# Kernel optimization log

Measured on AMD Instinct MI355X. Metric: run time of the kernel, lower is better.

## Reference

```python
import math
import jax, jax.numpy as jnp
from jax import lax

D_MODEL = 1024
BATCH = 32
SEQ = 256
DEPTH = 4
DEC_BATCH = 8
DEC_SEQ = 4096
PAST_LEN = 256

GRID_W = 64
N_EVEN = (DEPTH + 1) // 2
N_ODD = DEPTH // 2
A_WIDTH = D_MODEL // 2
A_GROUPS = 4
A_CH = A_WIDTH // A_GROUPS
CHUNK = 128
B_WIDTH = D_MODEL // 2
HYENA_ORDER = 2
FILTER_BANDS = 16
FILTER_EMB = 2 * FILTER_BANDS + 1
FILTER_HIDDEN = 64
IN_EVEN = 2 * A_WIDTH + (HYENA_ORDER + 1) * B_WIDTH
MIX_EVEN = A_WIDTH + B_WIDTH
MLA_HEADS = 8
Q_RANK = D_MODEL // 2
KV_RANK = D_MODEL // 4
NOPE_DIM = 128
ROPE_DIM = 64
V_DIM = 128
QK_DIM = NOPE_DIM + ROPE_DIM
ROPE_BASE = 10000.0
Q_BLOCK = 128
D_FF = ((8 * D_MODEL // 3 + 127) // 128) * 128
EPS = 1e-6


def rmsnorm(x, g):
    xf = x.astype(jnp.float32)
    y = xf * lax.rsqrt(jnp.mean(xf * xf, axis=-1, keepdims=True) + EPS)
    return (y * g.astype(jnp.float32)).astype(x.dtype)


def dwconv3(x, w, b):
    xp = jnp.pad(x, ((0, 0), (1, 1), (0, 0)))
    return xp[:, :-2] * w[0] + xp[:, 1:-1] * w[1] + xp[:, 2:] * w[2] + b


def adaln(cond, w, b):
    m = jax.nn.silu(cond) @ w + b
    return jnp.split(m[:, None, :], 6, axis=-1)


def axial_rope(x, seq_len):
    rows = seq_len // GRID_W
    row = jnp.repeat(jnp.arange(rows), GRID_W)
    col = jnp.tile(jnp.arange(GRID_W), rows)
    half = ROPE_DIM // 2
    inv = 1.0 / (ROPE_BASE ** (jnp.arange(0, half, 2, dtype=jnp.float32) / half))

    def rot(xa, pos):
        ang = pos.astype(jnp.float32)[:, None] * inv[None]
        cos = jnp.cos(ang)[None, :, None, :]
        sin = jnp.sin(ang)[None, :, None, :]
        x1, x2 = jnp.split(xa.astype(jnp.float32), 2, axis=-1)
        return jnp.concatenate([x1 * cos - x2 * sin, x2 * cos + x1 * sin], axis=-1)

    xr, xc = jnp.split(x, 2, axis=-1)
    return jnp.concatenate([rot(xr, row), rot(xc, col)], axis=-1).astype(x.dtype)


def rope_heads(x, seq_len):
    return jnp.concatenate([x[..., :NOPE_DIM], axial_rope(x[..., NOPE_DIM:], seq_len)], axis=-1)


def hyena_filters(L, w1, b1, w2, b2, w3, freq, decay):
    f32 = jnp.float32
    t = jnp.arange(L, dtype=f32)
    tn = t / L
    bands = jnp.arange(1, FILTER_BANDS + 1, dtype=f32)
    ang = (2.0 * math.pi) * tn[:, None] * bands[None]
    z = jnp.concatenate([tn[:, None], jnp.sin(ang), jnp.cos(ang)], axis=-1)
    fr = freq.astype(f32)
    h = jnp.sin(fr * (z @ w1.astype(f32) + b1.astype(f32)))
    h = jnp.sin(fr * (h @ w2.astype(f32) + b2.astype(f32)))
    h = (h @ w3.astype(f32)).reshape(L, HYENA_ORDER, B_WIDTH)
    dist = jnp.abs(t - L // 2) / L
    h = h * jnp.exp(-jnp.abs(decay.astype(f32))[None] * dist[:, None, None])
    return h / (jnp.sum(jnp.abs(h), axis=0, keepdims=True) + EPS)


def long_conv(u, h, d):
    L = u.shape[1]
    n = 2 * L
    y = jnp.fft.irfft(jnp.fft.rfft(u, n=n, axis=1) * jnp.fft.rfft(h, n=n, axis=0)[None], n=n, axis=1)
    return y[:, L // 2: L // 2 + L] + u * d.astype(jnp.float32)


def even_mixer(h, P, i):
    B, L, _ = h.shape
    p = h @ P['mix_w_in'][i]
    u, v = jnp.split(jax.nn.gelu(p[..., :2 * A_WIDTH]), 2, axis=-1)
    v = v.reshape(B, L // CHUNK, CHUNK, A_GROUPS, A_CH)
    s = jnp.einsum('gpq,bnqgc->bnpgc', P['sgu_w'][i], v) + P['sgu_b'][i].T[None, None, :, :, None]
    a_out = u * s.reshape(B, L, A_WIDTH)
    xb = dwconv3(p[..., 2 * A_WIDTH:], P['hy_conv_w'][i], P['hy_conv_b'][i]).astype(jnp.float32)
    vb, x1, x2 = jnp.split(xb, 3, axis=-1)
    filt = hyena_filters(L, P['hy_f_w1'][i], P['hy_f_b1'][i], P['hy_f_w2'][i], P['hy_f_b2'][i],
                         P['hy_f_w3'][i], P['hy_f_freq'][i], P['hy_decay'][i])
    d = P['hy_d'][i]
    z = x1 * long_conv(vb, filt[:, 0], d[0])
    z = x2 * long_conv(z, filt[:, 1], d[1])
    return jnp.concatenate([a_out, z.astype(h.dtype)], axis=-1) @ P['mix_w_out'][i]


def mla_queries(h, P, j):
    B, L, _ = h.shape
    q = (rmsnorm(h @ P['mla_w_dq'][j], P['mla_q_norm'][j]) @ P['mla_w_uq'][j]).reshape(B, L, MLA_HEADS, QK_DIM)
    return rmsnorm(q, P['mla_q_head_norm'][j])


def mla_compress(h, P, j):
    dkv = h @ P['mla_w_dkv'][j]
    return rmsnorm(dkv[..., :KV_RANK], P['mla_kv_norm'][j]), dkv[..., KV_RANK:]


def mla_expand(ckv, krope, P, j):
    B, L, _ = ckv.shape
    kv = (ckv @ P['mla_w_ukv'][j]).reshape(B, L, MLA_HEADS, NOPE_DIM + V_DIM)
    k = jnp.concatenate([kv[..., :NOPE_DIM],
                         jnp.broadcast_to(krope[:, :, None, :], (B, L, MLA_HEADS, ROPE_DIM))], axis=-1)
    return rmsnorm(k, P['mla_k_head_norm'][j]), kv[..., NOPE_DIM:]


def block_attention(q, k, v):
    B, Lq, H, Dk = q.shape
    nb = Lq // Q_BLOCK
    scale = 1.0 / math.sqrt(Dk)
    qb = q.reshape(B, nb, Q_BLOCK, H, Dk).transpose(1, 0, 2, 3, 4)

    def one(qblk):
        s = jnp.einsum('bqhd,bkhd->bhqk', qblk, k).astype(jnp.float32) * scale
        pr = jax.nn.softmax(s, axis=-1)
        return jnp.einsum('bhqk,bkhd->bqhd', pr.astype(v.dtype), v)

    out = lax.map(one, qb)
    return out.transpose(1, 0, 2, 3, 4).reshape(B, Lq, H * v.shape[-1])


def conv_ffn(h, P, l):
    up = dwconv3(h @ P['ffn_w_up'][l], P['ffn_conv_w'][l], P['ffn_conv_b'][l])
    g, u = jnp.split(up, 2, axis=-1)
    return (jax.nn.silu(g) * u) @ P['ffn_w_down'][l]


def trunk(x, cond, P, ctx_cache):
    B, L, _ = x.shape
    latent = ctx_cache is not None
    new_ckv = []
    new_kr = []
    for l in range(DEPTH):
        sh1, sc1, g1, sh2, sc2, g2 = adaln(cond, P['ada_w'][l], P['ada_b'][l])
        h = rmsnorm(x, P['norm_g'][l, 0]) * (1.0 + sc1) + sh1
        if l % 2 == 0:
            out = even_mixer(h, P, l // 2)
        else:
            j = l // 2
            q = mla_queries(h, P, j)
            ckv, kr = mla_compress(h, P, j)
            k, v = mla_expand(ckv, kr, P, j)
            if latent:
                q = rope_heads(q, L)
                k = rope_heads(k, L)
                kc, vc = mla_expand(ctx_cache[0][:, j], ctx_cache[1][:, j], P, j)
                k = jnp.concatenate([k, kc], axis=1)
                v = jnp.concatenate([v, vc], axis=1)
            else:
                new_ckv.append(ckv)
                new_kr.append(kr)
            out = block_attention(q, k, v) @ P['mla_w_o'][j]
        x = x + g1 * out
        h = rmsnorm(x, P['norm_g'][l, 1]) * (1.0 + sc2) + sh2
        x = x + g2 * conv_ffn(h, P, l)
    return x, new_ckv, new_kr


def setup_inputs(seed: int = 0) -> dict:
    key = jax.random.key(seed)
    ks = iter(jax.random.split(key, 64))

    def nrm(shape, scale):
        return jax.random.normal(next(ks), shape, jnp.float32) * scale

    def gain(shape):
        return 1.0 + nrm(shape, 0.05)

    D = D_MODEL
    return {
        'x_prompt': nrm((BATCH, SEQ, D), 1.0),
        'x_sample': nrm((DEC_BATCH, DEC_SEQ, D), 1.0),
        'cache_ckv': nrm((DEC_BATCH, N_ODD, PAST_LEN, KV_RANK), 1.0),
        'cache_krope': nrm((DEC_BATCH, N_ODD, PAST_LEN, ROPE_DIM), 1.0),
        'c': nrm((DEC_BATCH, D), 1.0),
        'c_ctx': nrm((D,), 1.0),
        'ada_w': nrm((DEPTH, D, 6 * D), 0.5 * D ** -0.5),
        'ada_b': nrm((DEPTH, 6 * D), 0.02),
        'norm_g': gain((DEPTH, 2, D)),
        'mix_w_in': nrm((N_EVEN, D, IN_EVEN), D ** -0.5),
        'sgu_w': nrm((N_EVEN, A_GROUPS, CHUNK, CHUNK), CHUNK ** -0.5),
        'sgu_b': nrm((N_EVEN, A_GROUPS, CHUNK), 0.02),
        'hy_conv_w': nrm((N_EVEN, 3, (HYENA_ORDER + 1) * B_WIDTH), 3 ** -0.5),
        'hy_conv_b': nrm((N_EVEN, (HYENA_ORDER + 1) * B_WIDTH), 0.02),
        'hy_f_w1': nrm((N_EVEN, FILTER_EMB, FILTER_HIDDEN), FILTER_EMB ** -0.5),
        'hy_f_b1': nrm((N_EVEN, FILTER_HIDDEN), 0.02),
        'hy_f_w2': nrm((N_EVEN, FILTER_HIDDEN, FILTER_HIDDEN), FILTER_HIDDEN ** -0.5),
        'hy_f_b2': nrm((N_EVEN, FILTER_HIDDEN), 0.02),
        'hy_f_w3': nrm((N_EVEN, FILTER_HIDDEN, HYENA_ORDER * B_WIDTH), FILTER_HIDDEN ** -0.5),
        'hy_f_freq': 1.0 + nrm((N_EVEN, FILTER_HIDDEN), 0.1),
        'hy_decay': jax.random.uniform(next(ks), (N_EVEN, HYENA_ORDER, B_WIDTH), jnp.float32, 3.0, 15.0),
        'hy_d': nrm((N_EVEN, HYENA_ORDER, B_WIDTH), 0.1),
        'mix_w_out': nrm((N_EVEN, MIX_EVEN, D), MIX_EVEN ** -0.5),
        'mla_w_dq': nrm((N_ODD, D, Q_RANK), D ** -0.5),
        'mla_q_norm': gain((N_ODD, Q_RANK)),
        'mla_w_uq': nrm((N_ODD, Q_RANK, MLA_HEADS * QK_DIM), Q_RANK ** -0.5),
        'mla_w_dkv': nrm((N_ODD, D, KV_RANK + ROPE_DIM), D ** -0.5),
        'mla_kv_norm': gain((N_ODD, KV_RANK)),
        'mla_w_ukv': nrm((N_ODD, KV_RANK, MLA_HEADS * (NOPE_DIM + V_DIM)), KV_RANK ** -0.5),
        'mla_q_head_norm': gain((N_ODD, QK_DIM)),
        'mla_k_head_norm': gain((N_ODD, QK_DIM)),
        'mla_w_o': nrm((N_ODD, MLA_HEADS * V_DIM, D), (MLA_HEADS * V_DIM) ** -0.5),
        'ffn_w_up': nrm((DEPTH, D, 2 * D_FF), D ** -0.5),
        'ffn_conv_w': nrm((DEPTH, 3, 2 * D_FF), 3 ** -0.5),
        'ffn_conv_b': nrm((DEPTH, 2 * D_FF), 0.02),
        'ffn_w_down': nrm((DEPTH, D_FF, D), D_FF ** -0.5),
    }


def reference(x_prompt, x_sample, cache_ckv, cache_krope, c, c_ctx,
              ada_w, ada_b, norm_g,
              mix_w_in, sgu_w, sgu_b, hy_conv_w, hy_conv_b,
              hy_f_w1, hy_f_b1, hy_f_w2, hy_f_b2, hy_f_w3, hy_f_freq, hy_decay, hy_d, mix_w_out,
              mla_w_dq, mla_q_norm, mla_w_uq, mla_w_dkv, mla_kv_norm, mla_w_ukv,
              mla_q_head_norm, mla_k_head_norm, mla_w_o,
              ffn_w_up, ffn_conv_w, ffn_conv_b, ffn_w_down):
    P = {
        'ada_w': ada_w, 'ada_b': ada_b, 'norm_g': norm_g,
        'mix_w_in': mix_w_in, 'sgu_w': sgu_w, 'sgu_b': sgu_b,
        'hy_conv_w': hy_conv_w, 'hy_conv_b': hy_conv_b,
        'hy_f_w1': hy_f_w1, 'hy_f_b1': hy_f_b1, 'hy_f_w2': hy_f_w2, 'hy_f_b2': hy_f_b2,
        'hy_f_w3': hy_f_w3, 'hy_f_freq': hy_f_freq, 'hy_decay': hy_decay, 'hy_d': hy_d,
        'mix_w_out': mix_w_out,
        'mla_w_dq': mla_w_dq, 'mla_q_norm': mla_q_norm, 'mla_w_uq': mla_w_uq,
        'mla_w_dkv': mla_w_dkv, 'mla_kv_norm': mla_kv_norm, 'mla_w_ukv': mla_w_ukv,
        'mla_q_head_norm': mla_q_head_norm, 'mla_k_head_norm': mla_k_head_norm, 'mla_w_o': mla_w_o,
        'ffn_w_up': ffn_w_up, 'ffn_conv_w': ffn_conv_w, 'ffn_conv_b': ffn_conv_b, 'ffn_w_down': ffn_w_down,
    }
    y_prompt, ckv_list, kr_list = trunk(x_prompt, c_ctx[None, :], P, None)
    new_cache_ckv = jnp.stack(ckv_list, axis=1)
    new_cache_krope = jnp.stack(kr_list, axis=1)
# ... rest of the reference not shown
```

## Files before the change

kernel.hip:

```cpp
#include <hip/hip_runtime.h>
#include <hip/hip_cooperative_groups.h>
#include <cstdio>
namespace cg = cooperative_groups;

typedef unsigned short u16;
using bf16x8 = __attribute__((ext_vector_type(8))) short;
using f32x4 = __attribute__((ext_vector_type(4))) float;
using f32x16 = __attribute__((ext_vector_type(16))) float;
#define DI __device__ __forceinline__

constexpr int T = 40960;
constexpr int TP = 8192;
constexpr int TK = 43008;
constexpr float EPS = 1e-6f;
constexpr size_t LDS_BYTES = 139264;

constexpr size_t OFF_WMIXIN = 0;
constexpr size_t OFF_WMIXOUT = OFF_WMIXIN + (size_t)2 * 2560 * 1024 * 2;
constexpr size_t OFF_WDQKV = OFF_WMIXOUT + (size_t)2 * 1024 * 1024 * 2;
constexpr size_t OFF_WUQ = OFF_WDQKV + (size_t)2 * 1024 * 1024 * 2;
constexpr size_t OFF_WUKV = OFF_WUQ + (size_t)2 * 1536 * 512 * 2;
constexpr size_t OFF_WO = OFF_WUKV + (size_t)2 * 2048 * 256 * 2;
constexpr size_t OFF_WSGU = OFF_WO + (size_t)2 * 1024 * 1024 * 2;
constexpr size_t OFF_WUP = OFF_WSGU + (size_t)2 * 4 * 128 * 128 * 2;
// ... 282 lines not shown
  float* red = w3s + 512;
  float* nrm = red + 512;
  float* hbuf = nrm + 8;
  const float* H2 = (const float*)(p.ws() + OFF_H2);
  u16* FILT = (u16*)(p.ws() + OFF_FILT);
  for (int u = blockIdx.x; u < 512; u += gridDim.x) {
    const int kind = (u >> 7) & 1, i = u >> 8, cg8 = (u & 127) * 8;
    const int L = kind ? 4096 : 256, tbase = kind ? 256 : 0;
    __syncthreads();
    { const int j = tid >> 3, cc = tid & 7; w3s[j * 8 + cc] = p.in(18)[((size_t)i * 64 + j) * 1024 + cg8 + cc]; }
    __syncthreads();
    const int cc = tid & 7, tq = tid >> 3;
    const int col = cg8 + cc, o = col >> 9, c = col & 511;
    const float dec = fabsf(p.in(20)[(i * 2 + o) * 512 + c]);
    float asum = 0.f;
    for (int t = tq; t < L; t += 64) {
      const float4* hr = (const float4*)(H2 + ((size_t)i * 4352 + tbase + t) * 64);
      float a = 0.f;
#pragma unroll
      for (int j4 = 0; j4 < 16; ++j4) {
        const float4 hv = hr[j4];
        a += hv.x * w3s[(j4 * 4 + 0) * 8 + cc]; a += hv.y * w3s[(j4 * 4 + 1) * 8 + cc];
        a += hv.z * w3s[(j4 * 4 + 2) * 8 + cc]; a += hv.w * w3s[(j4 * 4 + 3) * 8 + cc];
      }
      const float dist = fabsf((float)(t - L / 2)) / (float)L;
      a *= expf(-dec * dist);
      hbuf[cc * L + t] = a;
      asum += fabsf(a);
    }
    red[tid] = asum;
    __syncthreads();
    if (tid < 8) { float s = 0.f; for (int q = 0; q < 64; ++q) s += red[q * 8 + tid]; nrm[tid] = 1.f / (s + EPS); }
    __syncthreads();
    for (int idx = tid; idx < 8 * L; idx += 512) {
      const int c2 = idx / L, t = idx - c2 * L;
      const int col2 = cg8 + c2, o2 = col2 >> 9, cch = col2 & 511;
      FILT[((size_t)(i * 2 + o2) * 512 + cch) * 4352 + tbase + t] = f2bf(hbuf[c2 * L + t] * nrm[c2]);
    }
  }
  __syncthreads();
}

DI void phase_norm(const PV& p, int l, int part, int lx) {
  const int tid_ = TIDX(); const int lane = tid_ & 63, wid = tid_ >> 6;
  const float* MOD = (const float*)(p.ws() + OFF_MOD);
  const float* g = p.in(8) + (size_t)(l * 2 + part) * 1024;
  u16* H = (u16*)(p.ws() + OFF_A + A_H);
  const int stride = gridDim.x * 8;
  for (int row0 = blockIdx.x * 8 + wid; row0 < T; row0 += 2 * stride) {
    float4 v[2][4];
#pragma unroll
    for (int w = 0; w < 2; ++w) {
      const int row = row0 + w * stride;
      if (row < T) {
        const float* xr = xin_row(p, lx, row);
#pragma unroll
        for (int i = 0; i < 4; ++i) v[w][i] = *(const float4*)(xr + (i * 64 + lane) * 4);
      }
    }
#pragma unroll
    for (int w = 0; w < 2; ++w) {
      const int row = row0 + w * stride;
      if (row < T) {
        float ss = 0.f;
#pragma unroll
        for (int i = 0; i < 4; ++i) ss += v[w][i].x * v[w][i].x + v[w][i].y * v[w][i].y + v[w][i].z * v[w][i].z + v[w][i].w * v[w][i].w;
        ss = wave_sum(ss, lane);
        const float r = rsqrtf(ss * (1.f / 1024.f) + EPS);
// ... 96 lines not shown
    const int am = slot % sm, bn = slot / sm;
    const int nSN = (nN + sn - 1) / sn, nS = (nM / sm) * nSN;
    for (int st = xcd; st < nS; st += 8) {
      const int tm = (st / nSN) * sm + am, tn = (st % nSN) * sn + bn;
      if (tn < nN) f(tm, tn);
    }
  } else {
    for (int t = blockIdx.x; t < nM * nN; t += gridDim.x) f(t / nN, t % nN);
  }
}


#define LAS __attribute__((address_space(3)))
constexpr int G8_HTB = 128 * 64 * 2;
DI int g8_lds_byte(int r, int c) { const int st = (r >> 4) * 2 + (c >> 5), rr = r & 15, cc = c & 31, ob = rr * 64 + cc * 2; return st * 1024 + (ob ^ (((ob >> 9) & 1) << 5)); }
DI void g8_stage_rc(int b, int& R, int& C) { const int st = b / 1024, sb = b % 1024, swz = sb ^ (((sb >> 9) & 1) << 5); R = (st >> 1) * 16 + swz / 64; C = (st & 1) * 32 + (swz % 64) / 2; }
template <int NM, int NN, int NN1, int SM1, int SN1, int SM2, int SN2>
struct TileSched {
  static constexpr int nSN1 = NN1 / SN1, nS1 = (NM / SM1) * nSN1, nSN2 = (NN - NN1) / SN2, nS2 = (NM / SM2) * nSN2, nT = NM * NN;
  int c;
  DI void init() { c = blockIdx.x; }
  DI bool next(int i, int& pm, int& pn) const {
    if (gridDim.x == 256) {
      const int xcd = c & 7, slot = c >> 3;
      int st = xcd + 8 * i;
      if (st < nS1) { pm = (st / nSN1) * SM1 + slot % SM1; pn = (st % nSN1) * SN1 + slot / SM1; return true; }
      st -= nS1;
      if (nS2 == 0 || st >= nS2) return false;
      pm = (st / (nSN2 > 0 ? nSN2 : 1)) * SM2 + slot % SM2; pn = NN1 + (st % (nSN2 > 0 ? nSN2 : 1)) * SN2 + slot / SM2; return true;
    }
    const int L = i * (int)gridDim.x + c; if (L >= nT) return false; pm = L / NN; pn = L % NN; return true;
  }
};
template <bool ABLK = false, class Sched, class Epi>
DI void gemm8(char* smem, const u16* A, const u16* Bt, int K, const Sched& S, const Epi& E) {
  LAS unsigned char* lds = (LAS unsigned char*)smem;
  const int tid = TIDX(), wid = __builtin_amdgcn_readfirstlane(tid >> 6), lane = tid & 63, wr = wid >> 2, wc = wid & 3, fr = lane & 15, fq = lane >> 4;
  const int nt = K / 64;
  unsigned voff[2], voffA[2];
#pragma unroll
  for (int i = 0; i < 2; ++i) { int R, C; g8_stage_rc(tid * 16 + i * 8192, R, C); voff[i] = (unsigned)(R * K + C) * 2u; voffA[i] = ABLK ? (unsigned)(R * 64 + C) * 2u : voff[i]; }
  const size_t kstep = 128, hstep = (size_t)128 * K * 2, tstep = 2 * hstep;
  const size_t kstepA = ABLK ? 32768 : kstep, hstepA = ABLK ? 16384 : hstep;
  const unsigned ldsw = (unsigned)wid * 1024u;
  const int aoff = g8_lds_byte(wr * 64 + fr, fq * 8), boff = g8_lds_byte(wc * 32 + fr, fq * 8);
#define G8_SA(b, h) (((b) * 2 + (h)) * G8_HTB)
#define G8_SB(b, h) ((4 + (b) * 2 + (h)) * G8_HTB)
#define G8_STAGE(bufoff, gbase) do { _Pragma("unroll") for (int _i = 0; _i < 2; ++_i) \
    __builtin_amdgcn_global_load_lds((const unsigned*)((const char*)(gbase) + voff[_i]), (LAS unsigned*)(lds + (bufoff) + ldsw + _i * 8192), 16, 0, 0); } while (0)
#define G8_STAGEA(bufoff, gbase) do { _Pragma("unroll") for (int _i = 0; _i < 2; ++_i) \
    __builtin_amdgcn_global_load_lds((const unsigned*)((const char*)(gbase) + voffA[_i]), (LAS unsigned*)(lds + (bufoff) + ldsw + _i * 8192), 16, 0, 0); } while (0)
#define G8_LDA(dst, b, h) do { _Pragma("unroll") for (int m = 0; m < 4; ++m) _Pragma("unroll") for (int k = 0; k < 2; ++k) dst[m][k] = *(const LAS bf16x8*)(lds + G8_SA(b, h) + aoff + m * 2048 + k * 1024); } while (0)
#define G8_LDB(dst, b, h) do { _Pragma("unroll") for (int n = 0; n < 2; ++n) _Pragma("unroll") for (int k = 0; k < 2; ++k) dst[n][k] = *(const LAS bf16x8*)(lds + G8_SB(b, h) + boff + n * 2048 + k * 1024); } while (0)
#define G8_MMA(ai, bj, At_, Bt_) do { __builtin_amdgcn_s_setprio(1); _Pragma("unroll") for (int m = 0; m < 4; ++m) _Pragma("unroll") for (int n = 0; n < 2; ++n) _Pragma("unroll") for (int k = 0; k < 2; ++k) \
    acc[ai][bj][m][n] = __builtin_amdgcn_mfma_f32_16x16x32_bf16(Bt_[n][k], At_[m][k], acc[ai][bj][m][n], 0, 0, 0); __builtin_amdgcn_s_setprio(0); } while (0)
#define G8_WAIT_V(n) asm volatile("s_waitcnt vmcnt(" #n ")" ::: "memory")
#define G8_WAIT_L(n) asm volatile("s_waitcnt lgkmcnt(" #n ")" ::: "memory")
#define G8_BAR __builtin_amdgcn_s_barrier()
#define G8_SCHED __builtin_amdgcn_sched_barrier(0)
  int cpm, cpn, npm = 0, npn = 0, ui = 0;
  if (!S.next(0, cpm, cpn)) return;
  f32x4 acc[2][2][4][2];
#pragma unroll
  for (int a = 0; a < 2; ++a)
#pragma unroll
    for (int b = 0; b < 2; ++b)
#pragma unroll
      for (int m = 0; m < 4; ++m)
#pragma unroll
        for (int n = 0; n < 2; ++n) acc[a][b][m][n] = f32x4{0.f, 0.f, 0.f, 0.f};
  bf16x8 At[4][2], B0[2][2], B1[2][2];
  const char* cA = (const char*)A + (size_t)cpm * tstep; const char* cB = (const char*)Bt + (size_t)cpn * tstep;
  G8_STAGE(G8_SB(0, 0), cB); G8_STAGEA(G8_SA(0, 0), cA); G8_STAGE(G8_SB(0, 1), cB + hstep); G8_STAGEA(G8_SA(0, 1), cA + hstepA);
  if (wr == 1) G8_BAR;
  G8_WAIT_V(4); G8_BAR;
  G8_STAGE(G8_SB(1, 0), cB + kstep); G8_STAGEA(G8_SA(1, 0), cA + kstepA); G8_STAGE(G8_SB(1, 1), cB + hstep + kstep);
  G8_WAIT_V(6); G8_BAR;
  for (;;) {
    const bool has_next = S.next(ui + 1, npm, npn);
    const char* nA = has_next ? (const char*)A + (size_t)npm * tstep : cA; const char* nB = has_next ? (const char*)Bt + (size_t)npn * tstep : cB;
#pragma unroll 1
    for (int t = 0; t < nt; t += 2) {
      const bool last = (t == nt - 2);
      const char* a1 = cA + (size_t)(t + 1) * kstepA;
      const char* a2 = last ? nA : cA + (size_t)(t + 2) * kstepA; const char* b2 = last ? nB : cB + (size_t)(t + 2) * kstep;
      const char* a3 = a2 + kstepA; const char* b3 = b2 + kstep;
      G8_LDB(B0, 0, 0); G8_SCHED; G8_LDA(At, 0, 0); G8_STAGEA(G8_SA(1, 1), a1 + hstepA);
      G8_WAIT_L(8); G8_BAR; G8_WAIT_L(0); G8_MMA(0, 0, At, B0); G8_BAR; G8_SCHED;
// ... 89 lines not shown
#pragma unroll
        for (int n = 0; n < 2; ++n)
#pragma unroll
          for (int k = 0; k < 2; ++k) acc[ai][m][n] = __builtin_amdgcn_mfma_f32_16x16x32_bf16(B0[n][k], At[m][k], acc[ai][m][n], 0, 0, 0);
    }
    asm volatile("s_waitcnt vmcnt(0)" ::: "memory");
    __syncthreads();
  }
#undef GH_STAGE
  E(acc, pm, pn, nh, wr, wc, fr, fq);
}

template <class F> struct ElemEpi {
  F f;
  DI void operator()(const f32x4 (&acc)[2][2][4][2], int pm, int pn, int wr, int wc, int fr, int fq) const {
    const int row0 = pm * 256 + wr * 64 + fr, col0 = pn * 256 + wc * 32 + 4 * fq;
#pragma unroll
    for (int ai = 0; ai < 2; ++ai)
#pragma unroll
      for (int m = 0; m < 4; ++m)
#pragma unroll
        for (int bj = 0; bj < 2; ++bj)
#pragma unroll
          for (int n = 0; n < 2; ++n) f(row0 + ai * 128 + m * 16, col0 + bj * 128 + n * 16, acc[ai][bj][m][n]);
  }
};
template <class F> DI ElemEpi<F> make_epi(F f) { return ElemEpi<F>{f}; }
template <int NM, int NN, int NN1, int SM1, int SN1, int SM2, int SN2, class F>
DI void gemm8_job(char* smem, const u16* A, const u16* Bt, int K, F f) {
  TileSched<NM, NN, NN1, SM1, SN1, SM2, SN2> S; S.init();
  gemm8(smem, A, Bt, K, S, make_epi(f));
}

DI void phase_mix_in(const PV& p, int i, char* smem) {
  const u16* H = (const u16*)(p.ws() + OFF_A + A_H);
  const u16* W = (const u16*)(p.ws() + OFF_WMIXIN) + (size_t)i * 2560 * 1024;
  u16* MIX = (u16*)(p.ws() + OFF_B + B_MIX);
  u16* VT = (u16*)(p.ws() + OFF_B + B_VT);
  u16* PRT = (u16*)(p.ws() + OFF_B + B_PRT);
  auto epi = [=](int m, int n, f32x4 v) {
    if (n < 512) {
      *(uint2*)(MIX + (size_t)m * 1024 + n) = pack4(gelu_tanh(v[0]), gelu_tanh(v[1]), gelu_tanh(v[2]), gelu_tanh(v[3]));
    } else if (n < 1024) {
      const int nn = n - 512, g = nn >> 7, c = nn & 127, chunk = m >> 7, q = m & 127;
      u16* b = VT + ((size_t)(g * 320 + chunk) * 128 + c) * 128 + q;
#pragma unroll
      for (int j = 0; j < 4; ++j) b[j * 128] = f2bf(gelu_tanh(v[j]));
    } else {
      const int cp = n - 1024;
      size_t off; int stride;
      if (m < TP) { off = (size_t)(m & ~255) * 1536 + (size_t)cp * 256 + (m & 255); stride = 256; }
      else { const int mm = m - TP; off = (size_t)(TP + (mm & ~4095)) * 1536 + (size_t)cp * 4096 + (mm & 4095); stride = 4096; }
#pragma unroll
      for (int j = 0; j < 4; ++j) PRT[off + (size_t)j * stride] = f2bf(v[j]);
    }
  };
  gemm8_job<160, 10, 8, 8, 4, 16, 2>(smem, H, W, 1024, epi);
}

DI void phase_sgu(const PV& p, int i, char* smem) {
  const u16* VT = (const u16*)(p.ws() + OFF_B + B_VT);
  const u16* W = (const u16*)(p.ws() + OFF_WSGU) + (size_t)i * 4 * 16384;
  u16* MIX = (u16*)(p.ws() + OFF_B + B_MIX);
  const float* sb = p.in(11) + i * 512;
  for (int u = blockIdx.x; u < 640; u += gridDim.x) {
    const int g = u / 160, tm = u % 160;
    auto epi = [=](int m, int n, f32x4 v, uint2 uu) {
      const int chunk = m >> 7, c = m & 127;
      const int t = chunk * 128 + n;
      const float bias = sb[g * 128 + n];
      u16* dst = MIX + (size_t)t * 1024 + g * 128 + c;
      *(uint2*)dst = pack4(lo16(uu.x) * (v[0] + bias), hi16(uu.x) * (v[1] + bias), lo16(uu.y) * (v[2] + bias), hi16(uu.y) * (v[3] + bias));
    };
    auto pre = [=](int m, int n) { return *(const uint2*)(MIX + (size_t)((m >> 7) * 128 + n) * 1024 + g * 128 + (m & 127)); };
    gemm_tile<false>(VT + (size_t)g * 320 * 128 * 128, 128, W + (size_t)g * 16384, 128, 128, tm * 256, 0, smem, epi, pre);
  }
}

DI size_t prt_off(int kind, int b, int cp) {
  return kind ? (size_t)(TP + b * 4096) * 1536 + (size_t)cp * 4096 : (size_t)(b * 256) * 1536 + (size_t)cp * 256;
}
DI size_t zt_off(int kind, int b, int c) {
  return kind ? (size_t)(TP + b * 4096) * 512 + (size_t)c * 4096 : (size_t)(b * 256) * 512 + (size_t)c * 256;
}
DI void phase_conv(const PV& p, int i, int ord, char* smem) {
  const int tid = TIDX(), lane = tid & 63, wid = tid >> 6;
  const u16* PRT = (const u16*)(p.ws() + OFF_B + B_PRT);
  const u16* FILT = (const u16*)(p.ws() + OFF_FILT);
  const u16* Z1 = (const u16*)(p.ws() + OFF_A + A_Z1);
  u16* ZO = (u16*)(p.ws() + OFF_A + (ord ? A_Z2 : A_Z1));
  const float* cw = p.in(12) + (size_t)i * 3 * 1536;
  const float* cb = p.in(13) + (size_t)i * 1536;
  u16* hc = (u16*)smem;
  char* Ub = smem + 68096;
  for (int u = blockIdx.x; u < 1024; u += gridDim.x) {
    const int kind = u < 512 ? 1 : 0, c = u & 511;
    const int L = kind ? 4096 : 256, NB = kind ? 8 : 32, LB = L >> 6, DD = L >> 7;
    const int US = (L + 8) * 2;
    const size_t fbase = ((size_t)(i * 2 + ord) * 512 + c) * 4352 + (kind ? 256 : 0);
    __syncthreads();
    {
      u16* tmp = (u16*)Ub;
      for (int idx = tid; idx < (L >> 3); idx += 512) *(uint4*)(tmp + idx * 8) = *(const uint4*)(FILT + fbase + idx * 8);
      __syncthreads();
      for (int idx = tid; idx < 8 * (L + 136); idx += 512) {
        const int cpy = idx / (L + 136), m = idx - cpy * (L + 136);
        const int x = L + 63 - m - cpy;
        hc[cpy * 4256 + m] = (x >= 0 && x < L) ? tmp[x] : (u16)0;
      }
      __syncthreads();
    }
    {
      const int ncr = L >> 3, total = NB * ncr;
      const float w0 = cw[c], w1 = cw[1536 + c], w2 = cw[3072 + c], bb = cb[c];
      for (int id = tid; id < total; id += 512) {
        const int b = id / ncr, t = (id - b * ncr) * 8;
        uint4 o;
        if (ord == 0) {
          const u16* src = PRT + prt_off(kind, b, c) + t;
          const uint4 raw = *(const uint4*)src;
          float e[10];
          e[0] = t > 0 ? bf2f(src[-1]) : 0.f;
          e[9] = t + 8 < L ? bf2f(src[8]) : 0.f;
          e[1] = lo16(raw.x); e[2] = hi16(raw.x); e[3] = lo16(raw.y); e[4] = hi16(raw.y);
          e[5] = lo16(raw.z); e[6] = hi16(raw.z); e[7] = lo16(raw.w); e[8] = hi16(raw.w);
          float r[8];
#pragma unroll
          for (int k = 0; k < 8; ++k) r[k] = w0 * e[k] + w1 * e[k + 1] + w2 * e[k + 2] + bb;
          o.x = pack2(r[0], r[1]); o.y = pack2(r[2], r[3]); o.z = pack2(r[4], r[5]); o.w = pack2(r[6], r[7]);
        } else {
          o = *(const uint4*)(Z1 + zt_off(kind, b, c) + t);
        }
        *(uint4*)(Ub + b * US + t * 2) = o;
      }
    }
    __syncthreads();
    const int ncols = LB * NB;
    if (wid * 64 < ncols) {
      const int il = lane & 31, q = lane >> 5;
      int t1c[2], bc[2];
#pragma unroll
      for (int nt = 0; nt < 2; ++nt) { const int col = wid * 64 + nt * 32 + il; t1c[nt] = col / NB; bc[nt] = col % NB; }
      const int t1lo = (wid * 64) / NB, t1hi = (wid * 64 + 63) / NB;
      const int dlo = max(-DD, t1lo - (LB - 1)), dhi = min(DD, t1hi);
      const int cpy = 7 - (il & 7);
      const char* abase = (const char*)hc + cpy * 8512 + 2 * (L / 2 + 63 - il - cpy + 8 * q);
      f32x16 acc[2][2];
#pragma unroll
      for (int a = 0; a < 2; ++a)
#pragma unroll
        for (int b = 0; b < 2; ++b)
#pragma unroll
          for (int r = 0; r < 16; ++r) acc[a][b][r] = 0.f;
      for (int d = dlo; d <= dhi; ++d) {
        bf16x8 bfr[2][4];
#pragma unroll
        for (int nt = 0; nt < 2; ++nt) {
          const int s1 = t1c[nt] - d;
          const bool valid = s1 >= 0 && s1 < LB;
          const char* bp = Ub + bc[nt] * US + ((valid ? s1 : 0) * 64 + 8 * q) * 2;
#pragma unroll
          for (int ks = 0; ks < 4; ++ks) {
            bf16x8 v = *(const bf16x8*)(bp + ks * 32);
            if (!valid) v = bf16x8{0, 0, 0, 0, 0, 0, 0, 0};
            bfr[nt][ks] = v;
          }
        }
#pragma unroll
        for (int mt = 0; mt < 2; ++mt)
#pragma unroll
          for (int ks = 0; ks < 4; ++ks) {
            const bf16x8 af = *(const bf16x8*)(abase + 2 * (-64 * d - 32 * mt + 16 * ks));
#pragma unroll
            for (int nt = 0; nt < 2; ++nt) acc[mt][nt] = __builtin_amdgcn_mfma_f32_32x32x16_bf16(af, bfr[nt][ks], acc[mt][nt], 0, 0, 0);
          }
      }
      const float dsk = p.in(21)[(i * 2 + ord) * 512 + c];
      const int gc = 512 * (ord + 1) + c;
      const float w0 = cw[gc], w1 = cw[1536 + gc], w2 = cw[3072 + gc], bb = cb[gc];
#pragma unroll
      for (int nt = 0; nt < 2; ++nt) {
        const int b = bc[nt];
        const u16* xrow = PRT + prt_off(kind, b, gc);
        u16* orow = ZO + zt_off(kind, b, c);
#pragma unroll
        for (int mt = 0; mt < 2; ++mt)
#pragma unroll
          for (int g = 0; g < 4; ++g) {
            const int t = 64 * t1c[nt] + mt * 32 + 8 * g + 4 * q;
            const uint2 uu = *(const uint2*)(Ub + b * US + t * 2);
            const uint2 xx = *(const uint2*)(xrow + t);
            const float em = t > 0 ? bf2f(xrow[t - 1]) : 0.f;
            const float ep = t + 4 < L ? bf2f(xrow[t + 4]) : 0.f;
            const float e0 = lo16(xx.x), e1 = hi16(xx.x), e2 = lo16(xx.y), e3 = hi16(xx.y);
            const float x0 = w0 * em + w1 * e0 + w2 * e1 + bb;
            const float x1 = w0 * e0 + w1 * e1 + w2 * e2 + bb;
            const float x2 = w0 * e1 + w1 * e2 + w2 * e3 + bb;
            const float x3 = w0 * e2 + w1 * e3 + w2 * ep + bb;
            const float y0 = acc[mt][nt][4 * g + 0] + lo16(uu.x) * dsk;
            const float y1 = acc[mt][nt][4 * g + 1] + hi16(uu.x) * dsk;
            const float y2 = acc[mt][nt][4 * g + 2] + lo16(uu.y) * dsk;
            const float y3 = acc[mt][nt][4 * g + 3] + hi16(uu.y) * dsk;
            *(uint2*)(orow + t) = pack4(x0 * y0, x1 * y1, x2 * y2, x3 * y3);
          }
      }
    }
  }
  __syncthreads();
}

DI void phase_ztrans(const PV& p, char* smem) {
  const int tid = TIDX();
  const u16* Z2 = (const u16*)(p.ws() + OFF_A + A_Z2);
  u16* MIX = (u16*)(p.ws() + OFF_B + B_MIX);
  u16* tl = (u16*)smem;
  for (int u4 = blockIdx.x * 4; u4 < 640 * 8; u4 += gridDim.x * 4) {
    const int tt0 = (u4 >> 3) * 64;
    const int kind = tt0 >= TP ? 1 : 0;
    const int b = kind ? (tt0 - TP) >> 12 : tt0 >> 8;
    const int tl0 = kind ? (tt0 - TP) & 4095 : tt0 & 255;
    __syncthreads();
    { const int c = tid >> 3, ch = tid & 7;
      uint4 v[4];
#pragma unroll
      for (int w = 0; w < 4; ++w) v[w] = *(const uint4*)(Z2 + zt_off(kind, b, ((u4 + w) & 7) * 64 + c) + tl0 + ch * 8);
#pragma unroll
      for (int w = 0; w < 4; ++w) *(uint4*)(tl + w * 4608 + c * 72 + ch * 8) = v[w]; }
    __syncthreads();
    { const int tr = tid >> 3, cc = (tid & 7) * 8;
#pragma unroll
      for (int w = 0; w < 4; ++w) {
        const u16* tw = tl + w * 4608;
        uint4 o;
        o.x = (unsigned)tw[(cc + 0) * 72 + tr] | ((unsigned)tw[(cc + 1) * 72 + tr] << 16);
        o.y = (unsigned)tw[(cc + 2) * 72 + tr] | ((unsigned)tw[(cc + 3) * 72 + tr] << 16);
// ... 527 lines not shown
            const float upv = m > 0 ? acc[ai][1][mp][n][J] : 0.f, unx = m < 3 ? acc[ai][1][mn][n][J] : 0.f;   \
            const float gp = dpp_ror1(fr == 15 ? gpv : g), gn = dpp_ror15(fr == 0 ? gnx : g);                \
            const float up = dpp_ror1(fr == 15 ? upv : u), un = dpp_ror15(fr == 0 ? unx : u);                \
            const float cg = w0g.C * gp + w1g.C * g + w2g.C * gn + bg.C;                                      \
            const float cu = w0u.C * up + w1u.C * u + w2u.C * un + bu.C;                                      \
            o[J] = silu(cg) * cu;                                                                             \
          }
          FFN_ONE(0, x) FFN_ONE(1, y) FFN_ONE(2, z) FFN_ONE(3, w)
#undef FFN_ONE
          *(uint2*)(ACT + act_blk(rbase + m * 16 + fr, a)) = pack4(o[0], o[1], o[2], o[3]);
          if ((m == 0 && fr < 2) || (m == 3 && fr >= 14)) {
            const int ri = m == 0 ? fr : fr - 12;
            u16* e = EDGE + (erow + ri) * 5632 + pn * 256 + wc * 32 + n * 16 + fq * 4;
            *(uint2*)e = pack4(acc[ai][0][m][n][0], acc[ai][0][m][n][1], acc[ai][0][m][n][2], acc[ai][0][m][n][3]);
            *(uint2*)(e + 128) = pack4(acc[ai][1][m][n][0], acc[ai][1][m][n][1], acc[ai][1][m][n][2], acc[ai][1][m][n][3]);
          }
        }
      }
    }
  }
};
DI void phase_ffn_up(const PV& p, int l, char* smem) {
  EpiFFN E;
  E.ACT = (u16*)(p.ws() + OFF_B + B_ACT); E.EDGE = (u16*)(p.ws() + OFF_EDGE);
  E.cw = p.in(33) + (size_t)l * 3 * 5632; E.cb = p.in(34) + (size_t)l * 5632;
  TileSched<160, 22, 16, 8, 4, 16, 2> S; S.init();
  gemm8(smem, (const u16*)(p.ws() + OFF_A + A_H), (const u16*)(p.ws() + OFF_WUP), 1024, S, E);
}
DI void phase_ffn_fix(const PV& p, int l) {
  const u16* EDGE = (const u16*)(p.ws() + OFF_EDGE);
  u16* ACT = (u16*)(p.ws() + OFF_B + B_ACT);
  const float* cw = p.in(33) + (size_t)l * 3 * 5632;
  const float* cb = p.in(34) + (size_t)l * 5632;
  const long gtid = (long)blockIdx.x * blockDim.x + TIDX(), gsz = (long)gridDim.x * blockDim.x;
  for (long idx = gtid; idx < (long)640 * 2 * 704; idx += gsz) {
    const int a = (int)(idx % 704) * 4, rr = (int)(idx / 704), which = rr & 1, sidx = rr >> 1;
    const int t = sidx * 64 + (which ? 63 : 0);
    const int tb = which ? t + 1 : t;
    const bool seqb = tb < TP ? (tb & 255) == 0 : ((tb - TP) & 4095) == 0;
    if (seqb) continue;
    const int pc = (a >> 7) * 256 + (a & 127);
    const u16 *pr, *cu, *nx;
    if (which == 0) { pr = EDGE + ((size_t)(sidx - 1) * 4 + 3) * 5632; cu = EDGE + ((size_t)sidx * 4 + 0) * 5632; nx = EDGE + ((size_t)sidx * 4 + 1) * 5632; }
    else { pr = EDGE + ((size_t)sidx * 4 + 2) * 5632; cu = EDGE + ((size_t)sidx * 4 + 3) * 5632; nx = EDGE + ((size_t)(sidx + 1) * 4 + 0) * 5632; }
    const uint2 gp = *(const uint2*)(pr + pc), gc = *(const uint2*)(cu + pc), gn = *(const uint2*)(nx + pc);
    const uint2 up = *(const uint2*)(pr + pc + 128), uc = *(const uint2*)(cu + pc + 128), un = *(const uint2*)(nx + pc + 128);
    const float4 w0g = *(const float4*)(cw + a), w1g = *(const float4*)(cw + 5632 + a), w2g = *(const float4*)(cw + 11264 + a), bg = *(const float4*)(cb + a);
    const float4 w0u = *(const float4*)(cw + 2816 + a), w1u = *(const float4*)(cw + 5632 + 2816 + a), w2u = *(const float4*)(cw + 11264 + 2816 + a), bu = *(const float4*)(cb + 2816 + a);
    const float g0 = w0g.x * lo16(gp.x) + w1g.x * lo16(gc.x) + w2g.x * lo16(gn.x) + bg.x, u0 = w0u.x * lo16(up.x) + w1u.x * lo16(uc.x) + w2u.x * lo16(un.x) + bu.x;
    const float g1 = w0g.y * hi16(gp.x) + w1g.y * hi16(gc.x) + w2g.y * hi16(gn.x) + bg.y, u1 = w0u.y * hi16(up.x) + w1u.y * hi16(uc.x) + w2u.y * hi16(un.x) + bu.y;
    const float g2 = w0g.z * lo16(gp.y) + w1g.z * lo16(gc.y) + w2g.z * lo16(gn.y) + bg.z, u2 = w0u.z * lo16(up.y) + w1u.z * lo16(uc.y) + w2u.z * lo16(un.y) + bu.z;
    const float g3 = w0g.w * hi16(gp.y) + w1g.w * hi16(gc.y) + w2g.w * hi16(gn.y) + bg.w, u3 = w0u.w * hi16(up.y) + w1u.w * hi16(uc.y) + w2u.w * hi16(un.y) + bu.w;
    *(uint2*)(ACT + act_blk(t, a)) = pack4(silu(g0) * u0, silu(g1) * u1, silu(g2) * u2, silu(g3) * u3);
  }
}

#ifndef PH
#define RUN(k, ...) __VA_ARGS__
#else
#define RUN(k, ...) if (PH == k) { __VA_ARGS__ }
#endif
extern "C" __global__ void __launch_bounds__(512) fwd_megakernel(Params kp) {
  extern __shared__ __attribute__((aligned(16))) char smem[];
  cg::grid_group grid = cg::this_grid();
  if (TIDX() == 0) {
    unsigned long long* t = (unsigned long long*)(smem + PARM_OFF);
#pragma unroll
    for (int k = 0; k < 36; ++k) t[k] = (unsigned long long)kp.in[k];
    t[36] = (unsigned long long)kp.out; t[37] = (unsigned long long)kp.ws;
// ... 77 lines not shown
```

Baseline: 8.181 ms.

## Split mix-in GEMM into transposed and plain passes; simplify hyena indexing

The even-layer input projection is split into two GEMM passes. The V/PRT columns use a swapped-operand MFMA so that transposed outputs are written as packed 4-element stores instead of scattered scalar stores, and the GELU columns run under a one-round schedule with half-tile fill work. The Hyena long-conv MFMA loop is restructured so each wave handles 32 columns per pass, looping twice instead of holding two column tiles, which cuts register use. Several divisions and modulos are replaced with shifts, and the FFN fix loop uses 32-bit indices. This adds scheduling complexity and the risk of imbalance between the two GEMM passes.

```diff
diff --git a/kernel.hip b/kernel.hip
--- a/kernel.hip
+++ b/kernel.hip
@@ -338,8 +338,9 @@
     __syncthreads();
     if (tid < 8) { float s = 0.f; for (int q = 0; q < 64; ++q) s += red[q * 8 + tid]; nrm[tid] = 1.f / (s + EPS); }
     __syncthreads();
+    const int lgL = kind ? 12 : 8;
     for (int idx = tid; idx < 8 * L; idx += 512) {
-      const int c2 = idx / L, t = idx - c2 * L;
+      const int c2 = idx >> lgL, t = idx & (L - 1);
       const int col2 = cg8 + c2, o2 = col2 >> 9, cch = col2 & 511;
       FILT[((size_t)(i * 2 + o2) * 512 + cch) * 4352 + tbase + t] = f2bf(hbuf[c2 * L + t] * nrm[c2]);
     }
@@ -502,7 +503,7 @@
     const int L = i * (int)gridDim.x + c; if (L >= nT) return false; pm = L / NN; pn = L % NN; return true;
   }
 };
-template <bool ABLK = false, class Sched, class Epi>
+template <bool ABLK = false, int SWM = 0, class Sched, class Epi>
 DI void gemm8(char* smem, const u16* A, const u16* Bt, int K, const Sched& S, const Epi& E) {
   LAS unsigned char* lds = (LAS unsigned char*)smem;
   const int tid = TIDX(), wid = __builtin_amdgcn_readfirstlane(tid >> 6), lane = tid & 63, wr = wid >> 2, wc = wid & 3, fr = lane & 15, fq = lane >> 4;
@@ -523,7 +524,8 @@
 #define G8_LDA(dst, b, h) do { _Pragma("unroll") for (int m = 0; m < 4; ++m) _Pragma("unroll") for (int k = 0; k < 2; ++k) dst[m][k] = *(const LAS bf16x8*)(lds + G8_SA(b, h) + aoff + m * 2048 + k * 1024); } while (0)
 #define G8_LDB(dst, b, h) do { _Pragma("unroll") for (int n = 0; n < 2; ++n) _Pragma("unroll") for (int k = 0; k < 2; ++k) dst[n][k] = *(const LAS bf16x8*)(lds + G8_SB(b, h) + boff + n * 2048 + k * 1024); } while (0)
 #define G8_MMA(ai, bj, At_, Bt_) do { __builtin_amdgcn_s_setprio(1); _Pragma("unroll") for (int m = 0; m < 4; ++m) _Pragma("unroll") for (int n = 0; n < 2; ++n) _Pragma("unroll") for (int k = 0; k < 2; ++k) \
-    acc[ai][bj][m][n] = __builtin_amdgcn_mfma_f32_16x16x32_bf16(Bt_[n][k], At_[m][k], acc[ai][bj][m][n], 0, 0, 0); __builtin_amdgcn_s_setprio(0); } while (0)
+    acc[ai][bj][m][n] = SWM == 2 ? __builtin_amdgcn_mfma_f32_16x16x32_bf16(At_[m][k], Bt_[n][k], acc[ai][bj][m][n], 0, 0, 0) \
+                                 : __builtin_amdgcn_mfma_f32_16x16x32_bf16(Bt_[n][k], At_[m][k], acc[ai][bj][m][n], 0, 0, 0); __builtin_amdgcn_s_setprio(0); } while (0)
 #define G8_WAIT_V(n) asm volatile("s_waitcnt vmcnt(" #n ")" ::: "memory")
 #define G8_WAIT_L(n) asm volatile("s_waitcnt lgkmcnt(" #n ")" ::: "memory")
 #define G8_BAR __builtin_amdgcn_s_barrier()
@@ -679,30 +681,99 @@
   gemm8(smem, A, Bt, K, S, make_epi(f));
 }
 
+struct EpiMixU {
+  u16* MIX;
+  DI void operator()(const f32x4 (&acc)[2][2][4][2], int pm, int pn, int wr, int wc, int fr, int fq) const {
+    const int row0 = pm * 256 + wr * 64 + fr, col0 = pn * 256 + wc * 32 + 4 * fq;
+#pragma unroll
+    for (int ai = 0; ai < 2; ++ai)
+#pragma unroll
+      for (int m = 0; m < 4; ++m)
+#pragma unroll
+        for (int bj = 0; bj < 2; ++bj)
+#pragma unroll
+          for (int n = 0; n < 2; ++n) {
+            const f32x4 v = acc[ai][bj][m][n];
+            *(uint2*)(MIX + (unsigned)((row0 + ai * 128 + m * 16) * 1024 + col0 + bj * 128 + n * 16)) = pack4(gelu_tanh(v[0]), gelu_tanh(v[1]), gelu_tanh(v[2]), gelu_tanh(v[3]));
+          }
+  }
+  DI void operator()(const f32x4 (&acc)[2][4][2], int pm, int pn, int nh, int wr, int wc, int fr, int fq) const {
+    const int row0 = pm * 256 + wr * 64 + fr, col0 = pn * 256 + nh * 128 + wc * 32 + 4 * fq;
+#pragma unroll
+    for (int ai = 0; ai < 2; ++ai)
+#pragma unroll
+      for (int m = 0; m < 4; ++m)
+#pragma unroll
+        for (int n = 0; n < 2; ++n) {
+          const f32x4 v = acc[ai][m][n];
+          *(uint2*)(MIX + (unsigned)((row0 + ai * 128 + m * 16) * 1024 + col0 + n * 16)) = pack4(gelu_tanh(v[0]), gelu_tanh(v[1]), gelu_tanh(v[2]), gelu_tanh(v[3]));
+        }
+  }
+};
+struct EpiMixV {
+  u16* VT; u16* PRT;
+  DI void operator()(const f32x4 (&acc)[2][2][4][2], int pm, int pn, int wr, int wc, int fr, int fq) const {
+    const int rowt = pm * 256;
+    if (pn < 2) {
+#pragma unroll
+      for (int ai = 0; ai < 2; ++ai)
+#pragma unroll
+        for (int bj = 0; bj < 2; ++bj) {
+          const unsigned g = (unsigned)(pn * 2 + bj), chunk = (unsigned)(pm * 2 + ai);
+          const unsigned base = ((g * 320u + chunk) * 128u) * 128u;
+#pragma unroll
+          for (int m = 0; m < 4; ++m)
+#pragma unroll
+            for (int n = 0; n < 2; ++n) {
+              const f32x4 v = acc[ai][bj][m][n];
+              const unsigned c = (unsigned)(wc * 32 + n * 16 + fr), q = (unsigned)(wr * 64 + m * 16 + 4 * fq);
+              *(uint2*)(VT + (base + c * 128u + q)) = pack4(gelu_tanh(v[0]), gelu_tanh(v[1]), gelu_tanh(v[2]), gelu_tanh(v[3]));
+            }
+        }
+    } else {
+      unsigned sbase, L;
+      if (rowt < TP) { sbase = (unsigned)rowt * 1536u; L = 256u; }
+      else { const int mm = rowt - TP; sbase = (unsigned)(TP + (mm & ~4095)) * 1536u + (unsigned)(mm & 4095); L = 4096u; }
+#pragma unroll
+      for (int ai = 0; ai < 2; ++ai)
+#pragma unroll
+        for (int bj = 0; bj < 2; ++bj)
+#pragma unroll
+          for (int m = 0; m < 4; ++m)
+#pragma unroll
+            for (int n = 0; n < 2; ++n) {
+              const f32x4 v = acc[ai][bj][m][n];
+              const unsigned cp = (unsigned)((pn - 2) * 256 + bj * 128 + wc * 32 + n * 16 + fr), tl = (unsigned)(ai * 128 + wr * 64 + m * 16 + 4 * fq);
+              *(uint2*)(PRT + (sbase + cp * L + tl)) = pack4(v[0], v[1], v[2], v[3]);
+            }
+    }
+  }
+};
+struct OneRoundSched {
+  int c;
+  DI void init() { c = blockIdx.x; }
+  DI bool next(int i, int& pm, int& pn) const {
+    if (gridDim.x == 256) { if (i > 0) return false; const int slot = c >> 3; pm = (c & 7) * 16 + (slot & 15); pn = slot >> 4; return true; }
+    const int L = i * (int)gridDim.x + c; if (L >= 320) return false; pm = L >> 1; pn = L & 1; return true;
+  }
+};
 DI void phase_mix_in(const PV& p, int i, char* smem) {
   const u16* H = (const u16*)(p.ws() + OFF_A + A_H);
   const u16* W = (const u16*)(p.ws() + OFF_WMIXIN) + (size_t)i * 2560 * 1024;
-  u16* MIX = (u16*)(p.ws() + OFF_B + B_MIX);
-  u16* VT = (u16*)(p.ws() + OFF_B + B_VT);
-  u16* PRT = (u16*)(p.ws() + OFF_B + B_PRT);
-  auto epi = [=](int m, int n, f32x4 v) {
-    if (n < 512) {
-      *(uint2*)(MIX + (size_t)m * 1024 + n) = pack4(gelu_tanh(v[0]), gelu_tanh(v[1]), gelu_tanh(v[2]), gelu_tanh(v[3]));
-    } else if (n < 1024) {
-      const int nn = n - 512, g = nn >> 7, c = nn & 127, chunk = m >> 7, q = m & 127;
-      u16* b = VT + ((size_t)(g * 320 + chunk) * 128 + c) * 128 + q;
-#pragma unroll
-      for (int j = 0; j < 4; ++j) b[j * 128] = f2bf(gelu_tanh(v[j]));
-    } else {
-      const int cp = n - 1024;
-      size_t off; int stride;
-      if (m < TP) { off = (size_t)(m & ~255) * 1536 + (size_t)cp * 256 + (m & 255); stride = 256; }
-      else { const int mm = m - TP; off = (size_t)(TP + (mm & ~4095)) * 1536 + (size_t)cp * 4096 + (mm & 4095); stride = 4096; }
-#pragma unroll
-      for (int j = 0; j < 4; ++j) PRT[off + (size_t)j * stride] = f2bf(v[j]);
-    }
-  };
-  gemm8_job<160, 10, 8, 8, 4, 16, 2>(smem, H, W, 1024, epi);
+  EpiMixV EV; EV.VT = (u16*)(p.ws() + OFF_B + B_VT); EV.PRT = (u16*)(p.ws() + OFF_B + B_PRT);
+  EpiMixU EU; EU.MIX = (u16*)(p.ws() + OFF_B + B_MIX);
+  {
+    TileSched<160, 8, 8, 8, 4, 32, 1> S; S.init();
+    gemm8<false, 2>(smem, H, W + (size_t)512 * 1024, 1024, S, EV);
+  }
+  {
+    OneRoundSched S; S.init();
+    gemm8<false, 0>(smem, H, W, 1024, S, EU);
+    if (gridDim.x == 256 && blockIdx.x < 128) {
+      const int tile = blockIdx.x >> 1, nh = blockIdx.x & 1;
+      gemm_half<false>(smem, H, W, 1024, 128 + (tile & 31), tile >> 5, nh, EU);
+    }
+  }
 }
 
 DI void phase_sgu(const PV& p, int i, char* smem) {
@@ -750,18 +821,19 @@
       u16* tmp = (u16*)Ub;
       for (int idx = tid; idx < (L >> 3); idx += 512) *(uint4*)(tmp + idx * 8) = *(const uint4*)(FILT + fbase + idx * 8);
       __syncthreads();
-      for (int idx = tid; idx < 8 * (L + 136); idx += 512) {
-        const int cpy = idx / (L + 136), m = idx - cpy * (L + 136);
-        const int x = L + 63 - m - cpy;
-        hc[cpy * 4256 + m] = (x >= 0 && x < L) ? tmp[x] : (u16)0;
-      }
+#pragma unroll 1
+      for (int cpy = 0; cpy < 8; ++cpy)
+        for (int m = tid; m < L + 136; m += 512) {
+          const int x = L + 63 - m - cpy;
+          hc[cpy * 4256 + m] = (x >= 0 && x < L) ? tmp[x] : (u16)0;
+        }
       __syncthreads();
     }
     {
-      const int ncr = L >> 3, total = NB * ncr;
+      const int lgn = kind ? 9 : 5, ncr = 1 << lgn, total = NB * ncr;
       const float w0 = cw[c], w1 = cw[1536 + c], w2 = cw[3072 + c], bb = cb[c];
       for (int id = tid; id < total; id += 512) {
-        const int b = id / ncr, t = (id - b * ncr) * 8;
+        const int b = id >> lgn, t = (id & (ncr - 1)) * 8;
         uint4 o;
         if (ord == 0) {
           const u16* src = PRT + prt_off(kind, b, c) + t;
@@ -783,34 +855,33 @@
     }
     __syncthreads();
     const int ncols = LB * NB;
-    if (wid * 64 < ncols) {
+#pragma unroll 1
+    for (int hf = 0; hf < 2; ++hf) {
+      const int jt = wid + 8 * hf;
+      if (jt * 32 >= ncols) break;
       const int il = lane & 31, q = lane >> 5;
-      int t1c[2], bc[2];
-#pragma unroll
-      for (int nt = 0; nt < 2; ++nt) { const int col = wid * 64 + nt * 32 + il; t1c[nt] = col / NB; bc[nt] = col % NB; }
-      const int t1lo = (wid * 64) / NB, t1hi = (wid * 64 + 63) / NB;
+      const int lgb = kind ? 3 : 5;
+      const int col = jt * 32 + il, t1c = col >> lgb, bc = col & (NB - 1);
+      const int t1lo = (jt * 32) >> lgb, t1hi = (jt * 32 + 31) >> lgb;
       const int dlo = max(-DD, t1lo - (LB - 1)), dhi = min(DD, t1hi);
       const int cpy = 7 - (il & 7);
       const char* abase = (const char*)hc + cpy * 8512 + 2 * (L / 2 + 63 - il - cpy + 8 * q);
-      f32x16 acc[2][2];
+      f32x16 acc[2];
 #pragma unroll
       for (int a = 0; a < 2; ++a)
 #pragma unroll
-        for (int b = 0; b < 2; ++b)
-#pragma unroll
-          for (int r = 0; r < 16; ++r) acc[a][b][r] = 0.f;
+        for (int r = 0; r < 16; ++r) acc[a][r] = 0.f;
       for (int d = dlo; d <= dhi; ++d) {
-        bf16x8 bfr[2][4];
-#pragma unroll
-        for (int nt = 0; nt < 2; ++nt) {
-          const int s1 = t1c[nt] - d;
+        bf16x8 bfr[4];
+        {
+          const int s1 = t1c - d;
           const bool valid = s1 >= 0 && s1 < LB;
-          const char* bp = Ub + bc[nt] * US + ((valid ? s1 : 0) * 64 + 8 * q) * 2;
+          const char* bp = Ub + bc * US + ((valid ? s1 : 0) * 64 + 8 * q) * 2;
 #pragma unroll
           for (int ks = 0; ks < 4; ++ks) {
             bf16x8 v = *(const bf16x8*)(bp + ks * 32);
             if (!valid) v = bf16x8{0, 0, 0, 0, 0, 0, 0, 0};
-            bfr[nt][ks] = v;
+            bfr[ks] = v;
           }
         }
 #pragma unroll
@@ -818,23 +889,21 @@
 #pragma unroll
           for (int ks = 0; ks < 4; ++ks) {
             const bf16x8 af = *(const bf16x8*)(abase + 2 * (-64 * d - 32 * mt + 16 * ks));
-#pragma unroll
-            for (int nt = 0; nt < 2; ++nt) acc[mt][nt] = __builtin_amdgcn_mfma_f32_32x32x16_bf16(af, bfr[nt][ks], acc[mt][nt], 0, 0, 0);
+            acc[mt] = __builtin_amdgcn_mfma_f32_32x32x16_bf16(af, bfr[ks], acc[mt], 0, 0, 0);
           }
       }
       const float dsk = p.in(21)[(i * 2 + ord) * 512 + c];
       const int gc = 512 * (ord + 1) + c;
       const float w0 = cw[gc], w1 = cw[1536 + gc], w2 = cw[3072 + gc], bb = cb[gc];
-#pragma unroll
-      for (int nt = 0; nt < 2; ++nt) {
-        const int b = bc[nt];
+      {
+        const int b = bc;
         const u16* xrow = PRT + prt_off(kind, b, gc);
         u16* orow = ZO + zt_off(kind, b, c);
 #pragma unroll
         for (int mt = 0; mt < 2; ++mt)
 #pragma unroll
           for (int g = 0; g < 4; ++g) {
-            const int t = 64 * t1c[nt] + mt * 32 + 8 * g + 4 * q;
+            const int t = 64 * t1c + mt * 32 + 8 * g + 4 * q;
             const uint2 uu = *(const uint2*)(Ub + b * US + t * 2);
             const uint2 xx = *(const uint2*)(xrow + t);
             const float em = t > 0 ? bf2f(xrow[t - 1]) : 0.f;
@@ -844,10 +913,10 @@
             const float x1 = w0 * e0 + w1 * e1 + w2 * e2 + bb;
             const float x2 = w0 * e1 + w1 * e2 + w2 * e3 + bb;
             const float x3 = w0 * e2 + w1 * e3 + w2 * ep + bb;
-            const float y0 = acc[mt][nt][4 * g + 0] + lo16(uu.x) * dsk;
-            const float y1 = acc[mt][nt][4 * g + 1] + hi16(uu.x) * dsk;
-            const float y2 = acc[mt][nt][4 * g + 2] + lo16(uu.y) * dsk;
-            const float y3 = acc[mt][nt][4 * g + 3] + hi16(uu.y) * dsk;
+            const float y0 = acc[mt][4 * g + 0] + lo16(uu.x) * dsk;
+            const float y1 = acc[mt][4 * g + 1] + hi16(uu.x) * dsk;
+            const float y2 = acc[mt][4 * g + 2] + lo16(uu.y) * dsk;
+            const float y3 = acc[mt][4 * g + 3] + hi16(uu.y) * dsk;
             *(uint2*)(orow + t) = pack4(x0 * y0, x1 * y1, x2 * y2, x3 * y3);
           }
       }
@@ -1441,9 +1510,10 @@
   u16* ACT = (u16*)(p.ws() + OFF_B + B_ACT);
   const float* cw = p.in(33) + (size_t)l * 3 * 5632;
   const float* cb = p.in(34) + (size_t)l * 5632;
-  const long gtid = (long)blockIdx.x * blockDim.x + TIDX(), gsz = (long)gridDim.x * blockDim.x;
-  for (long idx = gtid; idx < (long)640 * 2 * 704; idx += gsz) {
-    const int a = (int)(idx % 704) * 4, rr = (int)(idx / 704), which = rr & 1, sidx = rr >> 1;
+  const unsigned gtid = blockIdx.x * blockDim.x + (unsigned)TIDX(), gsz = gridDim.x * blockDim.x;
+  for (unsigned idx = gtid; idx < 640u * 2u * 704u; idx += gsz) {
+    const unsigned rq = idx / 704u;
+    const int a = (int)(idx - rq * 704u) * 4, rr = (int)rq, which = rr & 1, sidx = rr >> 1;
     const int t = sidx * 64 + (which ? 63 : 0);
     const int tb = which ? t + 1 : t;
     const bool seqb = tb < TP ? (tb & 255) == 0 : ((tb - TP) & 4095) == 0;
```

After: 8.063 ms. About the same (-1.4%).
